# Optimization experiments

Hardware: AMD Instinct MI355X
Metric: run time of the kernel (lower is better)

## Reference

```python
import jax
import jax.numpy as jnp
from jax import lax
import numpy as np

D_MODEL = 2048
BATCH = 4
SEQ = 2048
DEPTH = 4
DEC_BATCH = 8
DEC_SEQ = 4
PAST_LEN = 16384

N_MIXERS = 3
N_POOL_LAYERS = (DEPTH + 2) // 3
N_CHUNK_LAYERS = (DEPTH + 1) // 3
N_ATTN_LAYERS = DEPTH // 3

D_FF = 5504
RMS_EPS = 1e-6

POOL_WINDOWS = (2, 4, 8, 16)
POOL_GROUP = D_MODEL // len(POOL_WINDOWS)
POOL_BUF = max(POOL_WINDOWS) - 1

CHUNK = 128
CHUNK_WIDTH = D_MODEL
CHUNK_GROUPS = 8
CHUNK_GROUP_W = CHUNK_WIDTH // CHUNK_GROUPS

ATTN_GROUPS = ((128, 1), (512, 4), (2048, 16))
N_ATTN_GROUPS = len(ATTN_GROUPS)
HEADS_PER_GROUP = 16
HEAD_DIM = 128
ROPE_THETA = 10000.0
ATTN_SCALE = HEAD_DIM ** -0.5
NEG = float(np.finfo(np.float32).min)


def rms_norm(x, g):
    x32 = x.astype(jnp.float32)
    y = x32 * lax.rsqrt(jnp.mean(x32 * x32, axis=-1, keepdims=True) + RMS_EPS)
    return (y * g.astype(jnp.float32)).astype(x.dtype)


def swiglu(h, w_in, w_out):
    gate, up = jnp.split(h @ w_in, 2, axis=-1)
    return (jax.nn.silu(gate) * up) @ w_out


def pool_mixer(h, buf, start, w_pool, scale):
    B, T, _ = h.shape
    hb = jnp.concatenate([buf.astype(h.dtype), h], axis=1)
    hb32 = hb.astype(jnp.float32)
    cs = jnp.concatenate([jnp.zeros_like(hb32[:, :1]), jnp.cumsum(hb32, axis=1)], axis=1)
    pos = start + jnp.arange(T)
    h32 = h.astype(jnp.float32)
    hi = POOL_BUF + 1
    groups = []
    for g, w in enumerate(POOL_WINDOWS):
        sl = slice(g * POOL_GROUP, (g + 1) * POOL_GROUP)
        win_sum = cs[:, hi:hi + T, sl] - cs[:, hi - w:hi - w + T, sl]
        count = jnp.minimum(w, pos + 1).astype(jnp.float32)
        groups.append(win_sum / count[None, :, None] - h32[:, :, sl])
    pooled = jnp.stack(groups, axis=2)
    mixed = jnp.einsum('btgc,gcd->btgd', pooled, w_pool.astype(jnp.float32))
    out = mixed.reshape(B, T, D_MODEL) * scale.astype(jnp.float32)
    return out.astype(h.dtype), hb[:, -POOL_BUF:]


def chunk_proj(h, w_in, v_gain):
    u, v = jnp.split(jax.nn.gelu(h @ w_in, approximate=False), 2, axis=-1)
    return u, rms_norm(v, v_gain)


def causal_ws(w_s):
    mask = jnp.tril(jnp.ones((CHUNK, CHUNK), dtype=bool))
    return jnp.where(mask[None], w_s, jnp.zeros_like(w_s))


def chunk_mixer_prompt(h, w_in, v_gain, w_s, b_s, w_out):
    B, S, _ = h.shape
    u, v = chunk_proj(h, w_in, v_gain)
    vc = v.reshape(B, S // CHUNK, CHUNK, CHUNK_GROUPS, CHUNK_GROUP_W)
    mixed = jnp.einsum('bncgd,gqc->bnqgd', vc, causal_ws(w_s).astype(v.dtype))
    mixed = mixed + b_s.T.astype(v.dtype)[None, None, :, :, None]
    return (u * mixed.reshape(B, S, CHUNK_WIDTH)) @ w_out


def chunk_mixer_sample(h, w_in, v_gain, w_s, b_s, w_out):
    B, T, _ = h.shape
    u, v = chunk_proj(h, w_in, v_gain)
    ws = causal_ws(w_s)[:, :T, :T].astype(v.dtype)
    mixed = jnp.einsum('btgd,gqt->bqgd', v.reshape(B, T, CHUNK_GROUPS, CHUNK_GROUP_W), ws)
    mixed = mixed + b_s[:, :T].T.astype(v.dtype)[None, :, :, None]
    return (u * mixed.reshape(B, T, CHUNK_WIDTH)) @ w_out, v


def rope(x, pos):
    half = HEAD_DIM // 2
    freqs = ROPE_THETA ** (-2.0 * jnp.arange(half, dtype=jnp.float32) / HEAD_DIM)
    ang = pos.astype(jnp.float32)[:, None] * freqs[None, :]
    cos = jnp.cos(ang)[None, :, None, None, :]
    sin = jnp.sin(ang)[None, :, None, None, :]
    x32 = x.astype(jnp.float32)
    x1, x2 = x32[..., :half], x32[..., half:]
    return jnp.concatenate([x1 * cos - x2 * sin, x1 * sin + x2 * cos], axis=-1).astype(x.dtype)


def attn_qkv(h, pos, w_qkv, q_gain, k_gain):
    B, T, _ = h.shape
    qkv = (h @ w_qkv).reshape(B, T, 3, N_ATTN_GROUPS, HEADS_PER_GROUP, HEAD_DIM)
    q = rope(rms_norm(qkv[:, :, 0], q_gain), pos)
    k = rope(rms_norm(qkv[:, :, 1], k_gain), pos)
    return q, k, qkv[:, :, 2]


def dilated_attn_prompt(q, k, v, window, dil):
    B, S, H, E = q.shape
    R = window // dil
    n = S // dil
    nb = -(-n // R)
    n_pad = nb * R

    def to_blocks(x):
        x = x.reshape(B, n, dil, H, E).transpose(0, 2, 1, 3, 4)
        x = jnp.pad(x, ((0, 0), (0, 0), (0, n_pad - n), (0, 0), (0, 0)))
        return x.reshape(B, dil, nb, R, H, E)

    def with_prev(x):
        prev = jnp.pad(x, ((0, 0), (0, 0), (1, 0), (0, 0), (0, 0), (0, 0)))[:, :, :nb]
        return jnp.concatenate([prev, x], axis=3)

    qb = to_blocks(q)
    kk = with_prev(to_blocks(k))
    vv = with_prev(to_blocks(v))
    s = jnp.einsum('brnqhe,brnkhe->brnhqk', qb, kk, preferred_element_type=jnp.float32) * ATTN_SCALE
    qi = jnp.arange(R)[:, None]
    kj = jnp.arange(2 * R)[None, :]
    dist = R + qi - kj
    band = (dist >= 0) & (dist <= R)
    key_m = (jnp.arange(nb) * R - R)[:, None, None] + kj[None]
    mask = band[None] & (key_m >= 0)
    s = jnp.where(mask[None, None, :, None], s, NEG)
    lse = jax.nn.logsumexp(s, axis=-1)
    p = jnp.exp(s - lse[..., None])
    o = jnp.einsum('brnhqk,brnkhe->brnqhe', p, vv.astype(jnp.float32))
    o = o.reshape(B, dil, n_pad, H, E)[:, :, :n].transpose(0, 2, 1, 3, 4).reshape(B, S, H, E)
    lse = lse.transpose(0, 1, 2, 4, 3).reshape(B, dil, n_pad, H)[:, :, :n]
    lse = lse.transpose(0, 2, 1, 3).reshape(B, S, H)
    return o, lse


def dilated_attn_sample(q, k_new, v_new, cache_kv, window, dil):
    B, T, H, E = q.shape
    L = cache_kv.shape[1]
    R = window // dil
    k_all = jnp.concatenate([cache_kv[:, :, 0].astype(k_new.dtype), k_new], axis=1)
    v_all = jnp.concatenate([cache_kv[:, :, 1].astype(v_new.dtype), v_new], axis=1)
    idx = L + jnp.arange(T)[:, None] - dil * jnp.arange(R + 1)[None, :]
    valid = idx >= 0
    idx_c = jnp.clip(idx, 0, L + T - 1)
    kg = k_all[:, idx_c]
    vg = v_all[:, idx_c]
    s = jnp.einsum('bthe,btkhe->bthk', q, kg, preferred_element_type=jnp.float32) * ATTN_SCALE
    s = jnp.where(valid[None, :, None, :], s, NEG)
    lse = jax.nn.logsumexp(s, axis=-1)
    p = jnp.exp(s - lse[..., None])
    o = jnp.einsum('bthk,btkhe->bthe', p, vg.astype(jnp.float32))
    return o, lse


def combine_groups(outs, lses, w_out, dtype):
    alpha = jax.nn.softmax(jnp.stack(lses, axis=0), axis=0)
    o = jnp.einsum('gbth,gbthe->bthe', alpha, jnp.stack(outs, axis=0).astype(jnp.float32))
    B, T = o.shape[:2]
    return o.reshape(B, T, HEADS_PER_GROUP * HEAD_DIM).astype(dtype) @ w_out


def attn_mixer_prompt(h, w_qkv, q_gain, k_gain, w_out):
    B, S, _ = h.shape
    q, k, v = attn_qkv(h, jnp.arange(S), w_qkv, q_gain, k_gain)
    outs, lses, rows = [], [], []
    for g, (window, dil) in enumerate(ATTN_GROUPS):
        o, l = dilated_attn_prompt(q[:, :, g], k[:, :, g], v[:, :, g], window, dil)
        outs.append(o)
        lses.append(l)
        keep = min(window, S)
        rows.append(jnp.stack([k[:, S - keep:, g], v[:, S - keep:, g]], axis=2))
    return combine_groups(outs, lses, w_out, h.dtype), rows


def attn_mixer_sample(h, caches, w_qkv, q_gain, k_gain, w_out):
    B, T, _ = h.shape
    q, k, v = attn_qkv(h, PAST_LEN + jnp.arange(T), w_qkv, q_gain, k_gain)
    outs, lses, rows = [], [], []
    for g, (window, dil) in enumerate(ATTN_GROUPS):
        o, l = dilated_attn_sample(q[:, :, g], k[:, :, g], v[:, :, g], caches[g], window, dil)
        outs.append(o)
        lses.append(l)
        rows.append(jnp.stack([k[:, :, g], v[:, :, g]], axis=2))
    return combine_groups(outs, lses, w_out, h.dtype), rows


def setup_inputs(seed: int = 0) -> dict:
    key = jax.random.key(seed)
    ks = jax.random.split(key, 32)
    f32 = jnp.float32

    def nrm(k, shape, scale):
        return jax.random.normal(k, shape, f32) * scale

    def gain(k, shape, noise):
        return 1.0 + noise * jax.random.normal(k, shape, f32)

    attn_w = N_ATTN_GROUPS * HEADS_PER_GROUP * HEAD_DIM
    inp = {}
    inp['x_prompt'] = nrm(ks[0], (BATCH, SEQ, D_MODEL), 1.0)
    inp['x_sample'] = nrm(ks[1], (DEC_BATCH, DEC_SEQ, D_MODEL), 1.0)
    inp['state_pool'] = nrm(ks[2], (N_POOL_LAYERS, DEC_BATCH, POOL_BUF, D_MODEL), 1.0)
    for g, (window, _) in enumerate(ATTN_GROUPS):
        keep = min(window, PAST_LEN)
        inp['cache_kv_g%d' % g] = nrm(ks[3 + g], (N_ATTN_LAYERS, DEC_BATCH, keep, 2, HEADS_PER_GROUP, HEAD_DIM), 1.0)
    inp['norm_ffn1'] = gain(ks[6], (DEPTH, D_MODEL), 0.05)
    inp['ffn1_w_in'] = nrm(ks[7], (DEPTH, D_MODEL, 2 * D_FF), D_MODEL ** -0.5)
    inp['ffn1_w_out'] = nrm(ks[8], (DEPTH, D_FF, D_MODEL), D_FF ** -0.5)
    inp['norm_mix'] = gain(ks[9], (DEPTH, D_MODEL), 0.05)
    inp['norm_ffn2'] = gain(ks[10], (DEPTH, D_MODEL), 0.05)
    inp['ffn2_w_in'] = nrm(ks[11], (DEPTH, D_MODEL, 2 * D_FF), D_MODEL ** -0.5)
    inp['ffn2_w_out'] = nrm(ks[12], (DEPTH, D_FF, D_MODEL), D_FF ** -0.5)
    inp['pool_w'] = nrm(ks[13], (N_POOL_LAYERS, len(POOL_WINDOWS), POOL_GROUP, POOL_GROUP), POOL_GROUP ** -0.5)
    inp['pool_scale'] = gain(ks[14], (N_POOL_LAYERS, D_MODEL), 0.1)
    inp['chunk_w_in'] = nrm(ks[15], (N_CHUNK_LAYERS, D_MODEL, 2 * CHUNK_WIDTH), D_MODEL ** -0.5)
    inp['chunk_v_norm'] = gain(ks[16], (N_CHUNK_LAYERS, CHUNK_WIDTH), 0.05)
    inp['chunk_w_s'] = nrm(ks[17], (N_CHUNK_LAYERS, CHUNK_GROUPS, CHUNK, CHUNK), CHUNK ** -0.5)
    inp['chunk_b_s'] = gain(ks[18], (N_CHUNK_LAYERS, CHUNK_GROUPS, CHUNK), 0.1)
    inp['chunk_w_out'] = nrm(ks[19], (N_CHUNK_LAYERS, CHUNK_WIDTH, D_MODEL), CHUNK_WIDTH ** -0.5)
    inp['attn_w_qkv'] = nrm(ks[20], (N_ATTN_LAYERS, D_MODEL, 3 * attn_w), D_MODEL ** -0.5)
    inp['attn_q_norm'] = gain(ks[21], (N_ATTN_LAYERS, HEAD_DIM), 0.05)
    inp['attn_k_norm'] = gain(ks[22], (N_ATTN_LAYERS, HEAD_DIM), 0.05)
    inp['attn_w_out'] = nrm(ks[23], (N_ATTN_LAYERS, HEADS_PER_GROUP * HEAD_DIM, D_MODEL), (HEADS_PER_GROUP * HEAD_DIM) ** -0.5)
    return inp


def reference(x_prompt, x_sample, state_pool, cache_kv_g0, cache_kv_g1, cache_kv_g2,
              norm_ffn1, ffn1_w_in, ffn1_w_out, norm_mix, norm_ffn2, ffn2_w_in, ffn2_w_out,
              pool_w, pool_scale,
              chunk_w_in, chunk_v_norm, chunk_w_s, chunk_b_s, chunk_w_out,
              attn_w_qkv, attn_q_norm, attn_k_norm, attn_w_out):
    caches = (cache_kv_g0, cache_kv_g1, cache_kv_g2)
    xp, xs = x_prompt, x_sample
# ... rest of the reference not shown
```

## Files before the change

kernel.hip:

```cpp
#include <hip/hip_runtime.h>
#include <cstdio>
#include <cstdint>

#ifndef MK_N_LAUNCHES
#define MK_N_LAUNCHES 1
#endif

#define GAS __attribute__((address_space(1)))
#define LAS __attribute__((address_space(3)))
typedef unsigned short bf16_t;
typedef short bf16x8 __attribute__((ext_vector_type(8)));
typedef float f32x4 __attribute__((ext_vector_type(4)));
typedef float f32x2 __attribute__((ext_vector_type(2)));
typedef unsigned u32x4 __attribute__((ext_vector_type(4)));
typedef unsigned u32x2 __attribute__((ext_vector_type(2)));

constexpr int D = 2048, FF = 5504, SEQ = 2048, NBATCH = 4, MPR = 8192, MS = 32, MR = 8224, MPAD = 8448;
constexpr int NQKV = 18432, HD = 128, NH = 16, AW = 6144;
constexpr int DEC_B = 8, DEC_T = 4, PAST = 16384;
constexpr float EPS = 1e-6f;
constexpr float QSCALE = 0.08838834764831845f * 1.4426950408889634f;
constexpr float LN2 = 0.6931471805599453f;

constexpr size_t O_YP = 0, O_YS = 16777216, O_PP = 16842752, O_PS = 17088512, O_CV = 17580032, O_K0P = 17645568, O_K0S = 19742720,
// ... 74 lines not shown
    static constexpr bool PERM = true, INIT_ACC = false;
    bf16_t* H; const float* part; LAS float* tab; const LAS float* stab;
    __device__ __forceinline__ void prefetch(const Unit& u, int par) const { rstd_prefetch(part, tab, stab, u, par); }
    __device__ __forceinline__ void operator()(const f32x4 (&acc)[2][2][4][2], const Unit& u, int par, int wr, int wc, int fr, int fq) const {
        const int col0 = u.pn * 128 + wc * 32 + 8 * fq;
#pragma unroll
        for (int ai = 0; ai < 2; ++ai)
#pragma unroll
            for (int m = 0; m < 4; ++m) {
                const int rl = ai * HALF + wr * 64 + m * 16 + fr; const float rs = tab_rstd(tab, par, rl);
                float o[8];
#pragma unroll
                for (int n = 0; n < 2; ++n)
#pragma unroll
                    for (int j = 0; j < 4; ++j) { const float g = acc[ai][0][m][n][j] * rs, up = acc[ai][1][m][n][j] * rs;
                        const float e = __builtin_amdgcn_exp2f(g * -1.4426950408889634f); o[n * 4 + j] = g * up * __builtin_amdgcn_rcpf(1.0f + e); }
                u32x4 w; w.x = cvt_pk_bf16(o[0], o[1]); w.y = cvt_pk_bf16(o[2], o[3]); w.z = cvt_pk_bf16(o[4], o[5]); w.w = cvt_pk_bf16(o[6], o[7]);
                *(u32x4*)(H + (size_t)(u.pm * BM + rl) * FF + col0) = w;
            }
    }
};
template <bool INIT> struct EpiResT {
    static constexpr bool PERM = true, INIT_ACC = INIT;
    float* X; bf16_t* XB; float* part; float* OUT; const float* scale; const float* gnext; LAS float* red; float factor; int probe2 = 0;
    __device__ __forceinline__ void prefetch(const Unit&, int) const {}
    __device__ __forceinline__ void init(f32x4 (&acc)[2][2][4][2], const Unit& u, int wr, int wc, int fr, int fq) const {
        const int col0 = u.pn * BM + wc * 32 + 8 * fq; const float inv = 1.0f / factor;
#pragma unroll
        for (int ai = 0; ai < 2; ++ai)
#pragma unroll
            for (int m = 0; m < 4; ++m)
#pragma unroll
                for (int bj = 0; bj < 2; ++bj)
#pragma unroll
                    for (int n = 0; n < 2; ++n)
                        acc[ai][bj][m][n] = *(const f32x4*)(X + (size_t)(u.pm * BM + ai * HALF + wr * 64 + m * 16 + fr) * D + col0 + bj * HALF + 4 * n) * inv;
    }
    __device__ __forceinline__ void operator()(const f32x4 (&acc)[2][2][4][2], const Unit& u, int par, int wr, int wc, int fr, int fq) const {
        const int col0 = u.pn * BM + wc * 32 + 8 * fq;
        f32x4 gn[2][2], sc[2][2];
#pragma unroll
        for (int bj = 0; bj < 2; ++bj)
#pragma unroll
            for (int n = 0; n < 2; ++n) { const int c = col0 + bj * HALF + 4 * n; gn[bj][n] = gnext ? *(const f32x4*)(gnext + c) : (f32x4){1.f, 1.f, 1.f, 1.f};
                sc[bj][n] = (scale ? *(const f32x4*)(scale + c) : (f32x4){1.f, 1.f, 1.f, 1.f}) * ((probe2 && par == 0) ? 0.f : factor); }
#pragma unroll
        for (int ai = 0; ai < 2; ++ai)
#pragma unroll
            for (int m = 0; m < 4; ++m) {
                const int rl = ai * HALF + wr * 64 + m * 16 + fr, row = u.pm * BM + rl; float ss = 0.f;
#pragma unroll
                for (int bj = 0; bj < 2; ++bj) { const size_t off = (size_t)row * D + col0 + bj * HALF;
                    const f32x4 a0 = acc[ai][bj][m][0] * sc[bj][0], a1 = acc[ai][bj][m][1] * sc[bj][1];
                    const f32x4 x0 = INIT ? a0 : *(const f32x4*)(X + off) + a0, x1 = INIT ? a1 : *(const f32x4*)(X + off + 4) + a1;
                    *(f32x4*)(X + off) = x0; *(f32x4*)(X + off + 4) = x1; if (OUT && row < MR) { *(f32x4*)(OUT + off) = x0; *(f32x4*)(OUT + off + 4) = x1; }
                    const f32x4 g0 = x0 * gn[bj][0], g1 = x1 * gn[bj][1];
                    u32x4 w; w.x = cvt_pk_bf16(g0[0], g0[1]); w.y = cvt_pk_bf16(g0[2], g0[3]); w.z = cvt_pk_bf16(g1[0], g1[1]); w.w = cvt_pk_bf16(g1[2], g1[3]); *(u32x4*)(XB + off) = w;
                    ss += ((x0[0] * x0[0] + x0[1] * x0[1]) + (x0[2] * x0[2] + x0[3] * x0[3])) + ((x1[0] * x1[0] + x1[1] * x1[1]) + (x1[2] * x1[2] + x1[3] * x1[3])); }
                ss += __shfl_xor(ss, 16); ss += __shfl_xor(ss, 32);
                if (fq == 0) red[rl * 4 + wc] = ss;
                asm volatile("" ::: "memory");
            }
        asm volatile("s_waitcnt lgkmcnt(0)" ::: "memory"); __builtin_amdgcn_s_barrier(); asm volatile("" ::: "memory");
        if (threadIdx.x < 256) { const f32x4 r4 = *(const LAS f32x4*)(red + threadIdx.x * 4); part[(size_t)(u.pm * BM + threadIdx.x) * 8 + u.pn] = (r4[0] + r4[1]) + (r4[2] + r4[3]); }
    }
};
typedef EpiResT<false> EpiRes;
struct EpiGelu {
    static constexpr bool PERM = true, INIT_ACC = false;
    bf16_t* U; bf16_t* V; float* vpart; const float* part; LAS float* tab; const LAS float* stab;
    __device__ __forceinline__ void prefetch(const Unit& u, int par) const { rstd_prefetch(part, tab, stab, u, par); }
    __device__ __forceinline__ void operator()(const f32x4 (&acc)[2][2][4][2], const Unit& u, int par, int wr, int wc, int fr, int fq) const {
        const bool isv = u.pn >= 8; bf16_t* O = isv ? V : U; const int col0 = (u.pn & 7) * BM + wc * 32 + 8 * fq;
#pragma unroll
        for (int ai = 0; ai < 2; ++ai)
#pragma unroll
            for (int m = 0; m < 4; ++m) {
                const int rl = ai * HALF + wr * 64 + m * 16 + fr; const float rs = tab_rstd(tab, par, rl); float ss = 0.f;
// ... 13 lines not shown
    bf16_t* QP; bf16_t* KP; bf16_t* VB; float* out; const float* cs; const float* qg; const float* kg; const float* part; LAS float* tab; const LAS float* stab; LAS float* red;
    __device__ __forceinline__ void prefetch(const Unit& u, int par) const { rstd_prefetch(part, tab, stab, u, par); }
    __device__ __forceinline__ float* kv_out(int row, int g, int kv) const {
        const int keep = g == 0 ? 128 : (g == 1 ? 512 : 2048);
        if (row < MPR) { const int t = row & (SEQ - 1), b = row >> 11; if (t < SEQ - keep) return nullptr;
            return out + (g == 0 ? O_K0P : (g == 1 ? O_K1P : O_K2P)) + ((size_t)(b * keep + (t - (SEQ - keep))) * 2 + kv) * 2048; }
        if (row < MR) return out + (g == 0 ? O_K0S : (g == 1 ? O_K1S : O_K2S)) + ((size_t)(row - MPR) * 2 + kv) * 2048;
        return nullptr;
    }
    __device__ __forceinline__ void operator()(const f32x4 (&acc)[2][2][4][2], const Unit& u, int par, int wr, int wc, int fr, int fq) const {
        const int s = u.pn / 24, g = (u.pn % 24) >> 3, hp = u.pn & 7;
        if (s == 2) {
#pragma unroll
            for (int ai = 0; ai < 2; ++ai)
#pragma unroll
                for (int m = 0; m < 4; ++m) {
                    const int rl = ai * HALF + wr * 64 + m * 16 + fr, row = u.pm * BM + rl; const float rs = tab_rstd(tab, par, rl);
                    float* ov = kv_out(row, g, 1);
#pragma unroll
                    for (int bj = 0; bj < 2; ++bj) {
                        const f32x4 v0 = acc[ai][bj][m][0] * rs, v1 = acc[ai][bj][m][1] * rs; const int col = g * 2048 + (2 * hp + bj) * 128 + wc * 32 + 8 * fq;
                        u32x4 w; w.x = cvt_pk_bf16(v0[0], v0[1]); w.y = cvt_pk_bf16(v0[2], v0[3]); w.z = cvt_pk_bf16(v1[0], v1[1]); w.w = cvt_pk_bf16(v1[2], v1[3]);
                        *(u32x4*)(VB + (size_t)row * AW + col) = w;
                        if (ov) { float* o = ov + (2 * hp + bj) * 128 + wc * 32 + 8 * fq; *(f32x4*)o = (f32x4){bflo(w.x), bfhi(w.x), bflo(w.y), bfhi(w.y)}; *(f32x4*)(o + 4) = (f32x4){bflo(w.z), bfhi(w.z), bflo(w.w), bfhi(w.w)}; }
                    }
                }
            return;
        }
#pragma unroll
        for (int ai = 0; ai < 2; ++ai)
#pragma unroll
            for (int m = 0; m < 4; ++m) {
                const int rl = ai * HALF + wr * 64 + m * 16 + fr; const float rs = tab_rstd(tab, par, rl); float ss = 0.f;
#pragma unroll
                for (int bj = 0; bj < 2; ++bj)
#pragma unroll
                    for (int n = 0; n < 2; ++n) { const f32x4 x = acc[ai][bj][m][n] * rs; ss += (x[0] * x[0] + x[1] * x[1]) + (x[2] * x[2] + x[3] * x[3]); }
                ss += __shfl_xor(ss, 16); ss += __shfl_xor(ss, 32);
                if (fq == 0) red[rl * 4 + wc] = ss;
            }
        asm volatile("s_waitcnt lgkmcnt(0)" ::: "memory"); __builtin_amdgcn_s_barrier(); asm volatile("" ::: "memory");
        const float* gain = s == 0 ? qg : kg; const int e1 = 32 * (wc & 1) + 8 * fq, head = 2 * hp + (wc >> 1);
        const f32x4 g1a = *(const f32x4*)(gain + e1), g1b = *(const f32x4*)(gain + e1 + 4), g2a = *(const f32x4*)(gain + 64 + e1), g2b = *(const f32x4*)(gain + 64 + e1 + 4);
        const float osc = s == 0 ? QSCALE : 1.0f; bf16_t* dstb = (s == 0 ? QP : KP) + g * 2048 + head * 128 + e1;
#pragma unroll
        for (int aim = 0; aim < 4; ++aim) { const int ai = aim >> 1, m0 = (aim & 1) * 2;
            f32x4 tca[2], tcb[2], tsa[2], tsb[2];
#pragma unroll
            for (int mm = 0; mm < 2; ++mm) { const int row = u.pm * BM + ai * HALF + wr * 64 + (m0 + mm) * 16 + fr;
                const int pi = row < MPR ? (row & (SEQ - 1)) : (row < MR ? SEQ + ((row - MPR) & 3) : 0); const float* cp = cs + (size_t)pi * 128 + e1;
                tca[mm] = *(const f32x4*)cp; tcb[mm] = *(const f32x4*)(cp + 4); tsa[mm] = *(const f32x4*)(cp + 64); tsb[mm] = *(const f32x4*)(cp + 68); }
            asm volatile("" ::: "memory");
#pragma unroll
            for (int mm = 0; mm < 2; ++mm) { const int m = m0 + mm;
                const int rl = ai * HALF + wr * 64 + m * 16 + fr, row = u.pm * BM + rl; const float rs = tab_rstd(tab, par, rl);
                const float tot = red[rl * 4 + (wc & 2)] + red[rl * 4 + (wc | 1)]; const float f = rs * rsqrtf(tot * (1.0f / 128.0f) + EPS);
                const f32x4 ca = tca[mm], cb = tcb[mm], sa = tsa[mm], sb = tsb[mm];
                const f32x4 y1a = acc[ai][0][m][0] * f * g1a, y1b = acc[ai][0][m][1] * f * g1b, y2a = acc[ai][1][m][0] * f * g2a, y2b = acc[ai][1][m][1] * f * g2b;
                const f32x4 o1a = y1a * ca - y2a * sa, o1b = y1b * cb - y2b * sb, o2a = y1a * sa + y2a * ca, o2b = y1b * sb + y2b * cb;
                u32x4 w1, w2;
                w1.x = cvt_pk_bf16(o1a[0] * osc, o1a[1] * osc); w1.y = cvt_pk_bf16(o1a[2] * osc, o1a[3] * osc); w1.z = cvt_pk_bf16(o1b[0] * osc, o1b[1] * osc); w1.w = cvt_pk_bf16(o1b[2] * osc, o1b[3] * osc);
                w2.x = cvt_pk_bf16(o2a[0] * osc, o2a[1] * osc); w2.y = cvt_pk_bf16(o2a[2] * osc, o2a[3] * osc); w2.z = cvt_pk_bf16(o2b[0] * osc, o2b[1] * osc); w2.w = cvt_pk_bf16(o2b[2] * osc, o2b[3] * osc);
                *(u32x4*)(dstb + (size_t)row * AW) = w1; *(u32x4*)(dstb + (size_t)row * AW + 64) = w2;
                if (s == 1) { float* ok = kv_out(row, g, 0);
                    if (ok) { ok += head * 128 + e1; *(f32x4*)ok = o1a; *(f32x4*)(ok + 4) = o1b; *(f32x4*)(ok + 64) = o2a; *(f32x4*)(ok + 68) = o2b; } }
            }
        }
    }
};

template <class Epi, int LDA, int LDB, int KK, int AGS, bool ALIGN_EPI, bool SP2>
__device__ __forceinline__ void gemm_phase(LAS unsigned char* lds, const Gemm g, const StaticOrder& S, const Epi& E) {
    int tid = threadIdx.x; asm volatile("" : "+v"(tid));
    const int wid = __builtin_amdgcn_readfirstlane(tid >> 6), lane = tid & 63, wr = wid >> 2, wc = wid & 3, fr = lane & 15, fq = lane >> 4;
    constexpr int nt = KK / BK;
    unsigned voffA[2], voffB[2];
#pragma unroll
    for (int i = 0; i < 2; ++i) { int R, C; stage_rc(tid * 16 + i * 8192, R, C); const int Rb = Epi::PERM ? ((R & ~31) + perm32(R & 31)) : R;
        voffA[i] = (unsigned)(R * LDA + C) * 2u; voffB[i] = (unsigned)(Rb * LDB + C) * 2u; }
    constexpr size_t kstep = (size_t)(BK * 2);
    constexpr size_t hstepA = (size_t)HALF * LDA * 2, hstepB = (size_t)HALF * LDB * 2;
    constexpr size_t tstepA = 2 * hstepA, tstepB = 2 * hstepB;
    const unsigned ldsw = (unsigned)wid * 1024u;
    const int aoff = lds_byte(wr * 64 + fr, fq * 8), boff = lds_byte(wc * 32 + fr, fq * 8);
#define PG8_UA(u) ((const char*)g.A + (size_t)(u).pm * tstepA + (AGS ? (size_t)((u).pn >> 1) * (size_t)AGS * 2 : (size_t)0))
#define PG8_UB(u) ((const char*)g.Bt + (size_t)(u).pn * tstepB)
#define PG8_SA(b, h) (((b) * 2 + (h)) * HTB)
#define PG8_SB(b, h) ((4 + (b) * 2 + (h)) * HTB)
// ... 295 lines not shown
    LDS_WAIT(); asm volatile("" ::: "memory");
}
__device__ __forceinline__ TrJob tr_job(const float* W, int N, int k0, int n0, bf16_t* WT, int ldo, const float* gn = nullptr) {
    TrJob J; J.src = W + (size_t)k0 * N + n0; J.dst = WT; J.gn = gn ? gn + n0 : nullptr; J.N = N; J.ldo = ldo; return J;
}
__device__ __forceinline__ void tr_item(const float* W, int N, int k0, int n0, bf16_t* WT, int ldo, LAS float* scr, int lane, const float* gn = nullptr) {
    const TrJob J = tr_job(W, N, k0, n0, WT, ldo, gn); f32x4 v[8]; tr_load(J, lane, v); asm volatile("" ::: "memory"); tr_flush(J, v, scr, lane);
}
constexpr int I_IN = 32 * 344, I_OUT = 86 * 64, I_FFN = I_IN + I_OUT;
__device__ __forceinline__ TrJob ffn_job(Frame& F, int s, int r) {
    unsigned char* ws = F.ws;
    if (r < I_IN) { const int kb = r / 344, nb = r % 344, n0 = nb * 32;
        const float* W = F.in[(s & 1) ? 11 : 7] + (size_t)(s >> 1) * D * 2 * FF;
        const int j = n0 < FF ? n0 : n0 - FF; const int drow = (j >> 7) * 256 + (n0 < FF ? 0 : 128) + (j & 127);
        return tr_job(W, 2 * FF, kb * 64, n0, (bf16_t*)(ws + WS_WIN + (size_t)s * WIN_BYTES) + (size_t)drow * D + kb * 64, D); }
    else { const int q = r - I_IN, kb = q / 64, nb = q % 64;
        const float* W = F.in[(s & 1) ? 12 : 8] + (size_t)(s >> 1) * FF * D;
        return tr_job(W, D, kb * 64, nb * 32, (bf16_t*)(ws + WS_WOUT + (size_t)s * WOUT_BYTES) + (size_t)(nb * 32) * FF + kb * 64, FF); }
}
__device__ __forceinline__ TrJob mixw_job(Frame& F, int it);
#ifndef CONV_NT
#define CONV_NT 2
#endif
template <int KIND> __device__ __forceinline__ void conv_run(Frame& F, int blk, int lo, int hi, int sw, int nsw, int lane) {
    LAS float* scr = (LAS float*)(F.lds + F.wave * 16384);
    for (int r = lo + sw; r < hi; r += CONV_NT * nsw) {
        TrJob J[CONV_NT]; f32x4 v[CONV_NT][8];
#pragma unroll
        for (int t = 0; t < CONV_NT; ++t) if (r + t * nsw < hi) { J[t] = KIND == 0 ? ffn_job(F, blk, r + t * nsw) : mixw_job(F, r + t * nsw); tr_load(J[t], lane, v[t]); }
        asm volatile("" ::: "memory");
#pragma unroll
        for (int t = 0; t < CONV_NT; ++t) if (r + t * nsw < hi) tr_flush(J[t], v[t], scr, lane);
    }
}
__device__ __forceinline__ void conv_block_range(Frame& F, int blk, int lo, int hi, int sw, int nsw, int lane) { conv_run<0>(F, blk, lo, hi, sw, nsw, lane); }
#ifndef SPW_F
#define SPW_F 10
#endif
#ifndef SPW_C
#define SPW_C 0
#endif
#ifndef SPW_Q
#define SPW_Q 10
#endif
constexpr int imin(int a, int b) { return a < b ? a : b; }
constexpr int CAP_F = 117 * 8 * SPW_F, CAP_C = 240 * 8 * SPW_C, CAP_Q = 184 * 8 * SPW_Q;
constexpr int TAILC = 128 * 8 * 7;
constexpr int DA = imin(CAP_F, I_FFN), D3 = imin(I_FFN, DA + CAP_C), D4 = imin(I_FFN, DA + (CAP_C - (D3 - DA))), D5 = imin(I_FFN, DA + CAP_Q), D6 = imin(I_FFN, DA + (CAP_Q - (D5 - DA)));
#ifndef MIXW_IN_SLACK
#define MIXW_IN_SLACK 1
#endif
constexpr int I_POOL = 8 * 16, I_CIN = 32 * 128, I_SQ = 32 * 64, I_QKV = 32 * 576, M_E3 = I_CIN, M_E4 = M_E3 + I_SQ, M_E5 = M_E4 + I_QKV, I_MIXW = M_E5 + I_SQ;
__device__ __forceinline__ TrJob mixw_job(Frame& F, int it) {
    unsigned char* ws = F.ws;
    if (it < M_E3) { const int r = it, kb = r / 128, nb = r % 128;
        return tr_job(F.in[15], 4096, kb * 64, nb * 32, (bf16_t*)(ws + WS_WCIN) + (size_t)(nb * 32) * D + kb * 64, D); }
    else if (it < M_E4) { const int r = it - M_E3, kb = r / 64, nb = r % 64;
        return tr_job(F.in[19], D, kb * 64, nb * 32, (bf16_t*)(ws + WS_WCOUT) + (size_t)(nb * 32) * D + kb * 64, D); }
    else if (it < M_E5) { const int r = it - M_E4, kb = r / 576, nb = r % 576, n0 = nb * 32, pn = n0 >> 8, i5 = (n0 >> 5) & 7;
        const int lam = pn < 48 ? (((i5 & 3) < 2 ? 0 : 128) + (i5 >> 2) * 64 + (i5 & 1) * 32) : (n0 & 255);
        return tr_job(F.in[20], NQKV, kb * 64, n0, (bf16_t*)(ws + WS_WQKV) + (size_t)(pn * 256 + lam) * D + kb * 64, D); }
    else { const int r = it - M_E5, kb = r / 64, nb = r % 64;
        return tr_job(F.in[23], D, kb * 64, nb * 32, (bf16_t*)(ws + WS_WAO) + (size_t)(nb * 32) * D + kb * 64, D); }
}
__device__ __forceinline__ void p0_prologue(Frame& F) {
    LAS float* scr = (LAS float*)(F.lds + F.wave * 16384);
    unsigned char* ws = F.ws;
    conv_block_range(F, 0, 0, I_FFN, F.gw, F.NGW, F.lane);
#pragma unroll 1
    for (int b = 1; b < 7; ++b) { const int lo0 = b == 3 ? D3 : b == 4 ? D4 : b == 5 ? D5 : b == 6 ? D6 : DA; const int lo = imin(lo0 + TAILC, I_FFN);
        conv_block_range(F, b, lo, I_FFN, F.gw, F.NGW, F.lane); }
    for (int it = F.gw; it < 8 * I_POOL; it += F.NGW) { const int jg = it / I_POOL, r = it % I_POOL, kb = r / 16, nb = r % 16;
        const float* W = F.in[13] + (size_t)jg * 512 * 512;
        tr_item(W, 512, kb * 64, nb * 32, (bf16_t*)(ws + WS_WPOOL + (size_t)(jg >> 2) * WPOOL_BYTES) + (size_t)((jg & 3) * 512 + nb * 32) * 512 + kb * 64, 512, scr, F.lane, F.in[14] + (size_t)(jg >> 2) * D + (jg & 3) * 512); }
#if !MIXW_IN_SLACK
    conv_run<1>(F, 0, 0, I_MIXW, F.gw, F.NGW, F.lane);
#endif
    { float* cst = (float*)(ws + WS_CS);
      for (int pi = F.gw; pi < SEQ + DEC_T; pi += F.NGW) { const int pos = pi < SEQ ? pi : PAST + (pi - SEQ);
          double a = (double)pos * ROPE_REV[F.lane]; a -= rint(a); const float rv = (float)a; cst[(size_t)pi * 128 + F.lane] = __builtin_amdgcn_cosf(rv); cst[(size_t)pi * 128 + 64 + F.lane] = __builtin_amdgcn_sinf(rv); } }
    { const float* w = F.in[17]; bf16_t* o = (bf16_t*)(ws + WS_WSB);
      for (int i = F.gw * 64 + F.lane; i < 8 * 128 * 128; i += F.NGW * 64) { const int q = (i >> 7) & 127, c = i & 127; const float v = c <= q ? w[i] : 0.f; o[i] = (bf16_t)(cvt_pk_bf16(v, 0.f) & 0xffffu); } }
    { float* X = (float*)(ws + WS_X); bf16_t* XB = (bf16_t*)(ws + WS_XB); float* part = (float*)(ws + WS_PART); const float* g0 = F.in[6];
      for (int m = F.gw; m < MPAD; m += F.NGW) {
          const float* src = m < MPR ? F.in[0] + (size_t)m * D : (m < MR ? F.in[1] + (size_t)(m - MPR) * D : nullptr);
          float ss = 0.f;
#pragma unroll
          for (int j = 0; j < 8; ++j) { const int c = 4 * F.lane + 256 * j; f32x4 v = src ? *(const f32x4*)(src + c) : (f32x4){0.f, 0.f, 0.f, 0.f};
              ss += (v[0] * v[0] + v[1] * v[1]) + (v[2] * v[2] + v[3] * v[3]);
              *(f32x4*)(X + (size_t)m * D + c) = v; const f32x4 g = *(const f32x4*)(g0 + c); v = v * g;
              u32x2 w; w.x = cvt_pk_bf16(v[0], v[1]); w.y = cvt_pk_bf16(v[2], v[3]); *(u32x2*)(XB + (size_t)m * D + c) = w; }
          ss = wave_sum(ss);
          if (F.lane < 8) part[(size_t)m * 8 + F.lane] = F.lane == 0 ? ss : 0.f;
          if (m >= MPR && m < MR) { float* sp = (float*)(ws + WS_SPART) + (size_t)(m - MPR) * 128; sp[F.lane] = F.lane == 0 ? ss : 0.f; sp[64 + F.lane] = 0.f; }
      } }
}

__device__ __forceinline__ float row_rstd8(const float* part, int row) {
    const f32x4* p = (const f32x4*)(part + (size_t)row * 8); const f32x4 a = p[0] + p[1];
    return rsqrtf(((a[0] + a[1]) + (a[2] + a[3])) * (1.0f / 2048.0f) + EPS);
}
__device__ __forceinline__ float row_rstd32(const float* part, int row) {
    const f32x4* p = (const f32x4*)(part + (size_t)row * 32); f32x4 a = p[0];
#pragma unroll
    for (int i = 1; i < 8; ++i) a += p[i];
    return rsqrtf(((a[0] + a[1]) + (a[2] + a[3])) * (1.0f / 2048.0f) + EPS);
}

template <int W> __device__ __forceinline__ void pool_prompt_item(Frame& F, int lane, int b, int t0, int cb, int j, const float* gmix) {
    const float* X = (const float*)(F.ws + WS_X); const float* part = (const float*)(F.ws + WS_PART); bf16_t* P = (bf16_t*)(F.ws + WS_POOLED);
    const int col = cb * 256 + 4 * lane; const f32x4 g = *(const f32x4*)(gmix + col);
    const int tl = t0 - 15 + lane;
    float rsv = 0.f; if (lane < 47 && tl >= 0) rsv = row_rstd8(part, b * SEQ + tl);
    const int rsi = __float_as_int(rsv);
    f32x4 h[16];
#pragma unroll
    for (int k = 0; k < 16; ++k) h[k] = (f32x4){0.f, 0.f, 0.f, 0.f};
#pragma unroll 1
// ... 425 lines not shown
        if (IN_PH()) {
#ifndef SKIP_G1
            pg8::Gemm g{(const bf16_t*)(ws + WS_XB), (const bf16_t*)(ws + WS_WIN + (size_t)s * WIN_BYTES)};
            sample_stats(spart, stab, F.tid);
            pg8::StaticOrder S; S.init(NMP, 43, F.G, OPAQUE_BID(), REP_FFNIN);
            pg8::EpiSwiglu E{(bf16_t*)(ws + WS_H), (const float*)(ws + WS_PART), tab, stab};
            pg8::gemm_phase<pg8::EpiSwiglu, D, D, D, 0, PG8_ALIGN, PG8_SP2>(F.lds, g, S, E);
            if (S.c >= 139 && s < 7) {
                int ln = F.lane; asm volatile("" : "+v"(ln)); conv_block_range(F, s + 1, 0, DA, (S.c - 139) * 8 + F.wave, 117 * 8, ln);
#if MIXW_IN_SLACK
                if (s < 5) { const int lo = s == 0 ? 0 : M_E4 + (s - 1) * (I_QKV / 3), hi = s == 0 ? M_E4 : (s == 4 ? I_MIXW : M_E4 + s * (I_QKV / 3));
                    conv_run<1>(F, 0, lo, hi, (S.c - 139) * 8 + F.wave, 117 * 8, ln); }
#endif
                }
#endif
        }
        SEAM();
        if (IN_PH()) {
#ifndef SKIP_G2
            pg8::Gemm g{(const bf16_t*)(ws + WS_H), (const bf16_t*)(ws + WS_WOUT + (size_t)s * WOUT_BYTES)};
            pg8::StaticOrder S; S.init(MPR / 256, 8, F.G, OPAQUE_BID(), REP_FFNOUT);
            const float* gnext = (s & 1) ? (s < 7 ? F.in[6] + (size_t)(layer + 1) * D : nullptr) : F.in[9] + (size_t)layer * D;
            pg8::EpiResT<REP_FFNOUT == 1> E{(float*)(ws + WS_X), (bf16_t*)(ws + WS_XB), (float*)(ws + WS_PART), s == 7 ? F.out : nullptr, nullptr, gnext, red, 0.5f, REP_FFNOUT == 2 ? 1 : 0};
            pg8::gemm_phase<pg8::EpiResT<REP_FFNOUT == 1>, FF, FF, FF, 0, true, PG8_SP2>(F.lds, g, S, E);
            { int ln = F.lane; asm volatile("" : "+v"(ln));
              skinny_out<FF, FF, FF, 0>(F.lds, F.vcu, F.wave, ln, g.A, g.Bt, E.X, E.XB, E.OUT, nullptr, gnext, 0.5f, (float*)(ws + WS_SPART));
              if (F.vcu >= 128 && s < 7) { const int b = s + 1, lo0 = b == 3 ? D3 : b == 4 ? D4 : b == 5 ? D5 : b == 6 ? D6 : DA;
                  conv_block_range(F, b, lo0, imin(lo0 + TAILC, I_FFN), (F.vcu - 128) * 8 + F.wave, 128 * 8, ln); } }
#endif
        }
        SEAM();
        if (s & 1) continue;
        const int kind = layer % 3;
        if (kind == 0) {
            const int j = layer / 3;
#ifndef SKIP_POOL
            if (IN_PH()) for (int rep = 0; rep < REP_POOL; ++rep) pool_phase(F, j, F.in[9] + (size_t)layer * D);
#endif
            SEAM();
            if (IN_PH()) {
#ifndef SKIP_G5
                pg8::Gemm g{(const bf16_t*)(ws + WS_POOLED), (const bf16_t*)(ws + WS_WPOOL + (size_t)j * WPOOL_BYTES)};
                pg8::StaticOrder S; S.init(MPR / 256, 8, F.G, OPAQUE_BID());
                pg8::EpiResT<true> E{(float*)(ws + WS_X), (bf16_t*)(ws + WS_XB), (float*)(ws + WS_PART), nullptr, nullptr, F.in[10] + (size_t)layer * D, red, 1.0f};
                pg8::gemm_phase<pg8::EpiResT<true>, D, 512, 512, 512, true, PG8_SP2>(F.lds, g, S, E);
                { int ln = F.lane; asm volatile("" : "+v"(ln));
                  skinny_out<D, 512, 512, 512>(F.lds, F.vcu, F.wave, ln, g.A, g.Bt, E.X, E.XB, nullptr, nullptr, E.gnext, 1.0f, (float*)(ws + WS_SPART)); }
#endif
            }
            SEAM();
            continue;
        }
        if (kind == 1) {
            if (IN_PH()) {
#ifndef SKIP_G3
                pg8::Gemm g{(const bf16_t*)(ws + WS_XB), (const bf16_t*)(ws + WS_WCIN)};
                sample_stats(spart, stab, F.tid);
                pg8::StaticOrder S; S.init(MPR / 256, 16, F.G, OPAQUE_BID(), REP_CIN);
                pg8::EpiGelu E{(bf16_t*)(ws + WS_U), (bf16_t*)(ws + WS_V), (float*)(ws + WS_VPART), (const float*)(ws + WS_PART), tab, stab};
                pg8::gemm_phase<pg8::EpiGelu, D, D, D, 0, PG8_ALIGN, PG8_SP2>(F.lds, g, S, E);
                { int ln = F.lane; asm volatile("" : "+v"(ln)); skinny_cin(F.lds, F.vcu, F.wave, ln, g.A, g.Bt, E.U, E.V, (float*)(ws + WS_SVPART), stab); }
#endif
            }
            SEAM();
#ifndef SKIP_MIX
            if (IN_PH()) for (int rep = 0; rep < REP_MIX; ++rep) chunk_mix_phase(F);
#endif
            SEAM();
        } else {
            if (IN_PH()) {
// ... 3 lines not shown
                pg8::StaticOrder S; S.init(NMP, 72, F.G, OPAQUE_BID(), REP_QKV);
                pg8::EpiQKV E{(bf16_t*)(ws + WS_QP), (bf16_t*)(ws + WS_KP), (bf16_t*)(ws + WS_VB), F.out, (const float*)(ws + WS_CS), F.in[21], F.in[22], (const float*)(ws + WS_PART), tab, stab, red};
                pg8::gemm_phase<pg8::EpiQKV, D, D, D, 0, true, PG8_SP2>(F.lds, g, S, E);
                if (S.c >= 72) { int ln = F.lane; asm volatile("" : "+v"(ln)); _Pragma("unroll 1") for (int b = 5; b < 8; ++b) conv_block_range(F, b, b == 7 ? imin(DA + TAILC, I_FFN) : DA, b == 5 ? D5 : b == 6 ? D6 : I_FFN, (S.c - 72) * 8 + F.wave, 184 * 8, ln); }
#endif
            }
            SEAM();
#ifndef SKIP_ATTN
            if (IN_PH()) for (int rep = 0; rep < REP_ATTN; ++rep) attn_phase(F);
#endif
            SEAM();
#ifndef SKIP_COMB
            if (IN_PH()) for (int rep = 0; rep < REP_COMB; ++rep) attn_combine_phase(F);
#endif
            SEAM();
        }
        if (IN_PH()) {
#ifndef SKIP_G6
            pg8::Gemm g{(const bf16_t*)(ws + (kind == 1 ? WS_Y : WS_OC)), (const bf16_t*)(ws + (kind == 1 ? WS_WCOUT : WS_WAO))};
            pg8::StaticOrder S; S.init(MPR / 256, 8, F.G, OPAQUE_BID());
            pg8::EpiResT<true> E{(float*)(ws + WS_X), (bf16_t*)(ws + WS_XB), (float*)(ws + WS_PART), nullptr, nullptr, F.in[10] + (size_t)layer * D, red, 1.0f};
            pg8::gemm_phase<pg8::EpiResT<true>, D, D, D, 0, true, PG8_SP2>(F.lds, g, S, E);
            { int ln = F.lane; asm volatile("" : "+v"(ln));
              skinny_out<D, D, D, 0>(F.lds, F.vcu, F.wave, ln, g.A, g.Bt, E.X, E.XB, nullptr, nullptr, E.gnext, 1.0f, (float*)(ws + WS_SPART)); }
#endif
        }
        SEAM();
    }
#undef IN_PH
#undef SEAM
}

extern "C" void kernel_launch(void* const* d_in, const int* in_sizes, int n_in, void* d_out, int out_size, void* d_ws, size_t ws_size, hipStream_t stream) {
    static int grid = 0;
    if (grid == 0) {
        if (n_in != 24 || (size_t)out_size != O_END || ws_size < WS_END) { fprintf(stderr, "kernel_launch: unexpected shapes: n_in %d out %d ws %zu (need %zu)\n", n_in, out_size, ws_size, (size_t)WS_END); grid = -1; return; }
        int dev = 0, cus = 0, per_cu = 0;
        if (hipGetDevice(&dev) != hipSuccess || hipDeviceGetAttribute(&cus, hipDeviceAttributeMultiprocessorCount, dev) != hipSuccess) { grid = -1; return; }
        if (hipFuncSetAttribute((const void*)mk_fwd, hipFuncAttributeMaxDynamicSharedMemorySize, LDS_BYTES) != hipSuccess) { fprintf(stderr, "kernel_launch: hipFuncSetAttribute failed\n"); grid = -1; return; }
        if (hipOccupancyMaxActiveBlocksPerMultiprocessor(&per_cu, (const void*)mk_fwd, 512, LDS_BYTES) != hipSuccess || per_cu < 1) fprintf(stderr, "kernel_launch: occupancy query says %d\n", per_cu);
        (void)hipGetLastError();
        grid = cus;
    }
    if (grid < 0) return;
    (void)hipMemsetAsync((char*)d_ws + WS_CTL, 0, CTL_ZERO_BYTES, stream);
    Args a{};
    for (int i = 0; i < 24; ++i) a.in[i] = (const float*)d_in[i];
// ... 9 lines not shown
```

Measured before the change: 5.551 ms.

## Defer weight conversion into phase slack, skip prompt X copy, use nontemporal output stores

Moves the tail conversion of FFN weight blocks 1-4 out of the prologue and into the skinny-output slack of later phases, handled by CUs 128 and above. The conversion tail is also shrunk and run with more jobs in flight. The prologue no longer copies prompt rows of x into the fp32 workspace; the first FFN residual epilogue reads x_prompt directly. The input-row loop is restructured to keep two rows' loads in flight, and final-output and KV-cache stores become nontemporal. The final residual epilogue now skips the X/XB/rstd updates when writing OUT. The risks are the ordering dependence between deferred conversions and the layers that use those weights, and the assumption that CU count is at least 128.

```diff
diff --git a/kernel.hip b/kernel.hip
--- a/kernel.hip
+++ b/kernel.hip
@@ -120,10 +120,10 @@
 };
 template <bool INIT> struct EpiResT {
     static constexpr bool PERM = true, INIT_ACC = INIT;
-    float* X; bf16_t* XB; float* part; float* OUT; const float* scale; const float* gnext; LAS float* red; float factor; int probe2 = 0;
+    float* X; bf16_t* XB; float* part; float* OUT; const float* scale; const float* gnext; LAS float* red; float factor; int probe2 = 0; const float* Xin = nullptr;
     __device__ __forceinline__ void prefetch(const Unit&, int) const {}
     __device__ __forceinline__ void init(f32x4 (&acc)[2][2][4][2], const Unit& u, int wr, int wc, int fr, int fq) const {
-        const int col0 = u.pn * BM + wc * 32 + 8 * fq; const float inv = 1.0f / factor;
+        const int col0 = u.pn * BM + wc * 32 + 8 * fq; const float inv = 1.0f / factor; const float* xs = Xin ? Xin : X;
 #pragma unroll
         for (int ai = 0; ai < 2; ++ai)
 #pragma unroll
@@ -132,7 +132,7 @@
                 for (int bj = 0; bj < 2; ++bj)
 #pragma unroll
                     for (int n = 0; n < 2; ++n)
-                        acc[ai][bj][m][n] = *(const f32x4*)(X + (size_t)(u.pm * BM + ai * HALF + wr * 64 + m * 16 + fr) * D + col0 + bj * HALF + 4 * n) * inv;
+                        acc[ai][bj][m][n] = *(const f32x4*)(xs + (size_t)(u.pm * BM + ai * HALF + wr * 64 + m * 16 + fr) * D + col0 + bj * HALF + 4 * n) * inv;
     }
     __device__ __forceinline__ void operator()(const f32x4 (&acc)[2][2][4][2], const Unit& u, int par, int wr, int wc, int fr, int fq) const {
         const int col0 = u.pn * BM + wc * 32 + 8 * fq;
@@ -151,7 +151,8 @@
                 for (int bj = 0; bj < 2; ++bj) { const size_t off = (size_t)row * D + col0 + bj * HALF;
                     const f32x4 a0 = acc[ai][bj][m][0] * sc[bj][0], a1 = acc[ai][bj][m][1] * sc[bj][1];
                     const f32x4 x0 = INIT ? a0 : *(const f32x4*)(X + off) + a0, x1 = INIT ? a1 : *(const f32x4*)(X + off + 4) + a1;
-                    *(f32x4*)(X + off) = x0; *(f32x4*)(X + off + 4) = x1; if (OUT && row < MR) { *(f32x4*)(OUT + off) = x0; *(f32x4*)(OUT + off + 4) = x1; }
+                    if (OUT) { if (row < MR) { __builtin_nontemporal_store(x0, (f32x4*)(OUT + off)); __builtin_nontemporal_store(x1, (f32x4*)(OUT + off + 4)); } continue; }
+                    *(f32x4*)(X + off) = x0; *(f32x4*)(X + off + 4) = x1;
                     const f32x4 g0 = x0 * gn[bj][0], g1 = x1 * gn[bj][1];
                     u32x4 w; w.x = cvt_pk_bf16(g0[0], g0[1]); w.y = cvt_pk_bf16(g0[2], g0[3]); w.z = cvt_pk_bf16(g1[0], g1[1]); w.w = cvt_pk_bf16(g1[2], g1[3]); *(u32x4*)(XB + off) = w;
                     ss += ((x0[0] * x0[0] + x0[1] * x0[1]) + (x0[2] * x0[2] + x0[3] * x0[3])) + ((x1[0] * x1[0] + x1[1] * x1[1]) + (x1[2] * x1[2] + x1[3] * x1[3])); }
@@ -211,7 +212,7 @@
                         const f32x4 v0 = acc[ai][bj][m][0] * rs, v1 = acc[ai][bj][m][1] * rs; const int col = g * 2048 + (2 * hp + bj) * 128 + wc * 32 + 8 * fq;
                         u32x4 w; w.x = cvt_pk_bf16(v0[0], v0[1]); w.y = cvt_pk_bf16(v0[2], v0[3]); w.z = cvt_pk_bf16(v1[0], v1[1]); w.w = cvt_pk_bf16(v1[2], v1[3]);
                         *(u32x4*)(VB + (size_t)row * AW + col) = w;
-                        if (ov) { float* o = ov + (2 * hp + bj) * 128 + wc * 32 + 8 * fq; *(f32x4*)o = (f32x4){bflo(w.x), bfhi(w.x), bflo(w.y), bfhi(w.y)}; *(f32x4*)(o + 4) = (f32x4){bflo(w.z), bfhi(w.z), bflo(w.w), bfhi(w.w)}; }
+                        if (ov) { float* o = ov + (2 * hp + bj) * 128 + wc * 32 + 8 * fq; __builtin_nontemporal_store((f32x4){bflo(w.x), bfhi(w.x), bflo(w.y), bfhi(w.y)}, (f32x4*)o); __builtin_nontemporal_store((f32x4){bflo(w.z), bfhi(w.z), bflo(w.w), bfhi(w.w)}, (f32x4*)(o + 4)); }
                     }
                 }
             return;
@@ -252,7 +253,7 @@
                 w2.x = cvt_pk_bf16(o2a[0] * osc, o2a[1] * osc); w2.y = cvt_pk_bf16(o2a[2] * osc, o2a[3] * osc); w2.z = cvt_pk_bf16(o2b[0] * osc, o2b[1] * osc); w2.w = cvt_pk_bf16(o2b[2] * osc, o2b[3] * osc);
                 *(u32x4*)(dstb + (size_t)row * AW) = w1; *(u32x4*)(dstb + (size_t)row * AW + 64) = w2;
                 if (s == 1) { float* ok = kv_out(row, g, 0);
-                    if (ok) { ok += head * 128 + e1; *(f32x4*)ok = o1a; *(f32x4*)(ok + 4) = o1b; *(f32x4*)(ok + 64) = o2a; *(f32x4*)(ok + 68) = o2b; } }
+                    if (ok) { ok += head * 128 + e1; __builtin_nontemporal_store(o1a, (f32x4*)ok); __builtin_nontemporal_store(o1b, (f32x4*)(ok + 4)); __builtin_nontemporal_store(o2a, (f32x4*)(ok + 64)); __builtin_nontemporal_store(o2b, (f32x4*)(ok + 68)); } }
             }
         }
     }
@@ -594,15 +595,15 @@
 #ifndef CONV_NT
 #define CONV_NT 2
 #endif
-template <int KIND> __device__ __forceinline__ void conv_run(Frame& F, int blk, int lo, int hi, int sw, int nsw, int lane) {
+template <int KIND, int NT = CONV_NT> __device__ __forceinline__ void conv_run(Frame& F, int blk, int lo, int hi, int sw, int nsw, int lane) {
     LAS float* scr = (LAS float*)(F.lds + F.wave * 16384);
-    for (int r = lo + sw; r < hi; r += CONV_NT * nsw) {
-        TrJob J[CONV_NT]; f32x4 v[CONV_NT][8];
-#pragma unroll
-        for (int t = 0; t < CONV_NT; ++t) if (r + t * nsw < hi) { J[t] = KIND == 0 ? ffn_job(F, blk, r + t * nsw) : mixw_job(F, r + t * nsw); tr_load(J[t], lane, v[t]); }
+    for (int r = lo + sw; r < hi; r += NT * nsw) {
+        TrJob J[NT]; f32x4 v[NT][8];
+#pragma unroll
+        for (int t = 0; t < NT; ++t) if (r + t * nsw < hi) { J[t] = KIND == 0 ? ffn_job(F, blk, r + t * nsw) : mixw_job(F, r + t * nsw); tr_load(J[t], lane, v[t]); }
         asm volatile("" ::: "memory");
 #pragma unroll
-        for (int t = 0; t < CONV_NT; ++t) if (r + t * nsw < hi) tr_flush(J[t], v[t], scr, lane);
+        for (int t = 0; t < NT; ++t) if (r + t * nsw < hi) tr_flush(J[t], v[t], scr, lane);
     }
 }
 __device__ __forceinline__ void conv_block_range(Frame& F, int blk, int lo, int hi, int sw, int nsw, int lane) { conv_run<0>(F, blk, lo, hi, sw, nsw, lane); }
@@ -617,7 +618,7 @@
 #endif
 constexpr int imin(int a, int b) { return a < b ? a : b; }
 constexpr int CAP_F = 117 * 8 * SPW_F, CAP_C = 240 * 8 * SPW_C, CAP_Q = 184 * 8 * SPW_Q;
-constexpr int TAILC = 128 * 8 * 7;
+constexpr int TAILC = 128 * 8 * 4;
 constexpr int DA = imin(CAP_F, I_FFN), D3 = imin(I_FFN, DA + CAP_C), D4 = imin(I_FFN, DA + (CAP_C - (D3 - DA))), D5 = imin(I_FFN, DA + CAP_Q), D6 = imin(I_FFN, DA + (CAP_Q - (D5 - DA)));
 #ifndef MIXW_IN_SLACK
 #define MIXW_IN_SLACK 1
@@ -635,12 +636,30 @@
     else { const int r = it - M_E5, kb = r / 64, nb = r % 64;
         return tr_job(F.in[23], D, kb * 64, nb * 32, (bf16_t*)(ws + WS_WAO) + (size_t)(nb * 32) * D + kb * 64, D); }
 }
+__device__ __forceinline__ const float* x_row_src(Frame& F, int m) { return m < MPR ? F.in[0] + (size_t)m * D : (m < MR ? F.in[1] + (size_t)(m - MPR) * D : nullptr); }
+__device__ __forceinline__ void x_row_load(const float* src, int lane, f32x4 (&v)[8]) {
+#pragma unroll
+    for (int j = 0; j < 8; ++j) v[j] = src ? *(const f32x4*)(src + 4 * lane + 256 * j) : (f32x4){0.f, 0.f, 0.f, 0.f};
+}
+__device__ __forceinline__ void x_row_store(Frame& F, int m, const f32x4 (&vin)[8]) {
+    unsigned char* ws = F.ws; float* X = (float*)(ws + WS_X); bf16_t* XB = (bf16_t*)(ws + WS_XB); float* part = (float*)(ws + WS_PART); const float* g0 = F.in[6];
+    float ss = 0.f;
+#pragma unroll
+    for (int j = 0; j < 8; ++j) { const int c = 4 * F.lane + 256 * j; f32x4 v = vin[j];
+        ss += (v[0] * v[0] + v[1] * v[1]) + (v[2] * v[2] + v[3] * v[3]);
+        if (m >= MPR) *(f32x4*)(X + (size_t)m * D + c) = v;
+        const f32x4 g = *(const f32x4*)(g0 + c); v = v * g;
+        u32x2 w; w.x = cvt_pk_bf16(v[0], v[1]); w.y = cvt_pk_bf16(v[2], v[3]); *(u32x2*)(XB + (size_t)m * D + c) = w; }
+    ss = wave_sum(ss);
+    if (F.lane < 8) part[(size_t)m * 8 + F.lane] = F.lane == 0 ? ss : 0.f;
+    if (m >= MPR && m < MR) { float* sp = (float*)(ws + WS_SPART) + (size_t)(m - MPR) * 128; sp[F.lane] = F.lane == 0 ? ss : 0.f; sp[64 + F.lane] = 0.f; }
+}
 __device__ __forceinline__ void p0_prologue(Frame& F) {
     LAS float* scr = (LAS float*)(F.lds + F.wave * 16384);
     unsigned char* ws = F.ws;
-    conv_block_range(F, 0, 0, I_FFN, F.gw, F.NGW, F.lane);
+    conv_run<0, 4>(F, 0, 0, I_FFN, F.gw, F.NGW, F.lane);
 #pragma unroll 1
-    for (int b = 1; b < 7; ++b) { const int lo0 = b == 3 ? D3 : b == 4 ? D4 : b == 5 ? D5 : b == 6 ? D6 : DA; const int lo = imin(lo0 + TAILC, I_FFN);
+    for (int b = 5; b < 7; ++b) { const int lo0 = b == 3 ? D3 : b == 4 ? D4 : b == 5 ? D5 : b == 6 ? D6 : DA; const int lo = imin(lo0 + TAILC, I_FFN);
         conv_block_range(F, b, lo, I_FFN, F.gw, F.NGW, F.lane); }
     for (int it = F.gw; it < 8 * I_POOL; it += F.NGW) { const int jg = it / I_POOL, r = it % I_POOL, kb = r / 16, nb = r % 16;
         const float* W = F.in[13] + (size_t)jg * 512 * 512;
@@ -653,19 +672,14 @@
           double a = (double)pos * ROPE_REV[F.lane]; a -= rint(a); const float rv = (float)a; cst[(size_t)pi * 128 + F.lane] = __builtin_amdgcn_cosf(rv); cst[(size_t)pi * 128 + 64 + F.lane] = __builtin_amdgcn_sinf(rv); } }
     { const float* w = F.in[17]; bf16_t* o = (bf16_t*)(ws + WS_WSB);
       for (int i = F.gw * 64 + F.lane; i < 8 * 128 * 128; i += F.NGW * 64) { const int q = (i >> 7) & 127, c = i & 127; const float v = c <= q ? w[i] : 0.f; o[i] = (bf16_t)(cvt_pk_bf16(v, 0.f) & 0xffffu); } }
-    { float* X = (float*)(ws + WS_X); bf16_t* XB = (bf16_t*)(ws + WS_XB); float* part = (float*)(ws + WS_PART); const float* g0 = F.in[6];
-      for (int m = F.gw; m < MPAD; m += F.NGW) {
-          const float* src = m < MPR ? F.in[0] + (size_t)m * D : (m < MR ? F.in[1] + (size_t)(m - MPR) * D : nullptr);
-          float ss = 0.f;
-#pragma unroll
-          for (int j = 0; j < 8; ++j) { const int c = 4 * F.lane + 256 * j; f32x4 v = src ? *(const f32x4*)(src + c) : (f32x4){0.f, 0.f, 0.f, 0.f};
-              ss += (v[0] * v[0] + v[1] * v[1]) + (v[2] * v[2] + v[3] * v[3]);
-              *(f32x4*)(X + (size_t)m * D + c) = v; const f32x4 g = *(const f32x4*)(g0 + c); v = v * g;
-              u32x2 w; w.x = cvt_pk_bf16(v[0], v[1]); w.y = cvt_pk_bf16(v[2], v[3]); *(u32x2*)(XB + (size_t)m * D + c) = w; }
-          ss = wave_sum(ss);
-          if (F.lane < 8) part[(size_t)m * 8 + F.lane] = F.lane == 0 ? ss : 0.f;
-          if (m >= MPR && m < MR) { float* sp = (float*)(ws + WS_SPART) + (size_t)(m - MPR) * 128; sp[F.lane] = F.lane == 0 ? ss : 0.f; sp[64 + F.lane] = 0.f; }
-      } }
+    for (int m0 = F.gw; m0 < MPAD; m0 += 2 * F.NGW) { const int m1 = m0 + F.NGW;
+        f32x4 va[8], vb[8];
+        x_row_load(x_row_src(F, m0), F.lane, va);
+        if (m1 < MPAD) x_row_load(x_row_src(F, m1), F.lane, vb);
+        asm volatile("" ::: "memory");
+        x_row_store(F, m0, va);
+        if (m1 < MPAD) x_row_store(F, m1, vb);
+    }
 }
 
 __device__ __forceinline__ float row_rstd8(const float* part, int row) {
@@ -1137,6 +1151,7 @@
             pg8::StaticOrder S; S.init(MPR / 256, 8, F.G, OPAQUE_BID(), REP_FFNOUT);
             const float* gnext = (s & 1) ? (s < 7 ? F.in[6] + (size_t)(layer + 1) * D : nullptr) : F.in[9] + (size_t)layer * D;
             pg8::EpiResT<REP_FFNOUT == 1> E{(float*)(ws + WS_X), (bf16_t*)(ws + WS_XB), (float*)(ws + WS_PART), s == 7 ? F.out : nullptr, nullptr, gnext, red, 0.5f, REP_FFNOUT == 2 ? 1 : 0};
+            if (s == 0) E.Xin = F.in[0];
             pg8::gemm_phase<pg8::EpiResT<REP_FFNOUT == 1>, FF, FF, FF, 0, true, PG8_SP2>(F.lds, g, S, E);
             { int ln = F.lane; asm volatile("" : "+v"(ln));
               skinny_out<FF, FF, FF, 0>(F.lds, F.vcu, F.wave, ln, g.A, g.Bt, E.X, E.XB, E.OUT, nullptr, gnext, 0.5f, (float*)(ws + WS_SPART));
@@ -1160,7 +1175,9 @@
                 pg8::EpiResT<true> E{(float*)(ws + WS_X), (bf16_t*)(ws + WS_XB), (float*)(ws + WS_PART), nullptr, nullptr, F.in[10] + (size_t)layer * D, red, 1.0f};
                 pg8::gemm_phase<pg8::EpiResT<true>, D, 512, 512, 512, true, PG8_SP2>(F.lds, g, S, E);
                 { int ln = F.lane; asm volatile("" : "+v"(ln));
-                  skinny_out<D, 512, 512, 512>(F.lds, F.vcu, F.wave, ln, g.A, g.Bt, E.X, E.XB, nullptr, nullptr, E.gnext, 1.0f, (float*)(ws + WS_SPART)); }
+                  skinny_out<D, 512, 512, 512>(F.lds, F.vcu, F.wave, ln, g.A, g.Bt, E.X, E.XB, nullptr, nullptr, E.gnext, 1.0f, (float*)(ws + WS_SPART));
+                  if (F.vcu >= 128 && s == 0) { _Pragma("unroll 1") for (int b = 1; b < 3; ++b)
+                      conv_block_range(F, b, imin(DA + TAILC, I_FFN), I_FFN, (F.vcu - 128) * 8 + F.wave, 128 * 8, ln); } }
 #endif
             }
             SEAM();
@@ -1210,7 +1227,9 @@
             pg8::EpiResT<true> E{(float*)(ws + WS_X), (bf16_t*)(ws + WS_XB), (float*)(ws + WS_PART), nullptr, nullptr, F.in[10] + (size_t)layer * D, red, 1.0f};
             pg8::gemm_phase<pg8::EpiResT<true>, D, D, D, 0, true, PG8_SP2>(F.lds, g, S, E);
             { int ln = F.lane; asm volatile("" : "+v"(ln));
-              skinny_out<D, D, D, 0>(F.lds, F.vcu, F.wave, ln, g.A, g.Bt, E.X, E.XB, nullptr, nullptr, E.gnext, 1.0f, (float*)(ws + WS_SPART)); }
+              skinny_out<D, D, D, 0>(F.lds, F.vcu, F.wave, ln, g.A, g.Bt, E.X, E.XB, nullptr, nullptr, E.gnext, 1.0f, (float*)(ws + WS_SPART));
+              if (F.vcu >= 128 && s == 2) { _Pragma("unroll 1") for (int b = 3; b < 5; ++b) { const int lo0 = b == 3 ? D3 : D4;
+                  conv_block_range(F, b, imin(lo0 + TAILC, I_FFN), I_FFN, (F.vcu - 128) * 8 + F.wave, 128 * 8, ln); } } }
 #endif
         }
         SEAM();
```

New measurement: 5.498 ms. About the same (-1.0%).
